# Optimization experiments

Hardware: AMD Instinct MI355X
Metric: run time of the kernel (lower is better)

Reference implementation:

```python
"""Hybrid bidirectional encoder block with parallel head groups (Hymba-style).

One layer:
  h  = RMSNorm(x)
  z  = h @ W_in                       -> [q | k | v | u] column partition
  ya = 2-D neighbourhood attention(q, k, v)   (16 heads x 64, QK-norm, 2-D rel-pos bias)
  ys = bidirectional S5 (u)           (64 channel groups x 16, 64-dim complex state per group) + GELU + GLU
  x  = x + concat(RMSNorm(ya), RMSNorm(ys)) @ W_out
  x  = x + SwiGLU(RMSNorm(x))

Inputs: x [BATCH, SEQ, D_MODEL] float32 plus per-layer parameters stacked on a leading DEPTH axis.
Output: [BATCH, SEQ, D_MODEL].
"""
import math
import jax, jax.numpy as jnp
from jax import lax

D_MODEL = 2048
BATCH = 4
SEQ = 4096
DEPTH = 1

GRID_W = 64
WIN_H = 8
WIN_W = 16
ATTN_WIDTH = D_MODEL // 2
SSM_WIDTH = D_MODEL - ATTN_WIDTH
MIX_WIDTH = ATTN_WIDTH + SSM_WIDTH
HEAD_DIM = 64
N_HEADS = ATTN_WIDTH // HEAD_DIM
SSM_GROUP_CH = 16
SSM_GROUPS = SSM_WIDTH // SSM_GROUP_CH
SSM_STATE = 64
N_DIRS = 2
D_FF = ((8 * D_MODEL + 3 * 256 - 1) // (3 * 256)) * 256
IN_WIDTH = 3 * ATTN_WIDTH + SSM_WIDTH
RMS_EPS = 1e-6
NEG_INF = -1e30


def rmsnorm(x, g):
    xf = x.astype(jnp.float32)
    y = xf * lax.rsqrt(jnp.mean(xf * xf, axis=-1, keepdims=True) + RMS_EPS)
    return (y * g.astype(jnp.float32)).astype(x.dtype)


def neighbourhood_attention(q, k, v, q_gain, k_gain, rpb):
    """q,k,v: [B, S, H, Dh]; rpb: [H, 2*WIN_H-1, 2*WIN_W-1]. Returns [B, S, H*Dh]."""
    b, s, h, dh = q.shape
    rows = s // GRID_W
    kh = min(WIN_H, rows)
    q = rmsnorm(q, q_gain)
    k = rmsnorm(k, k_gain)
    qg = q.reshape(b, rows, GRID_W, h, dh)
    kg = k.reshape(b, rows, GRID_W, h, dh)
    vg = v.reshape(b, rows, GRID_W, h, dh)
    r_idx = jnp.arange(rows)
    row_start = jnp.clip(r_idx - kh // 2, 0, rows - kh)
    key_rows = row_start[:, None] + jnp.arange(kh)[None, :]
    k_blk = kg[:, key_rows]
    v_blk = vg[:, key_rows]
    c_idx = jnp.arange(GRID_W)
    col_start = jnp.clip(c_idx - WIN_W // 2, 0, GRID_W - WIN_W)
    col_in = (c_idx[None, :] >= col_start[:, None]) & (c_idx[None, :] < col_start[:, None] + WIN_W)
    dr_idx = key_rows - r_idx[:, None] + (WIN_H - 1)
    dc_idx = jnp.clip(c_idx[None, :] - c_idx[:, None], -(WIN_W - 1), WIN_W - 1) + (WIN_W - 1)
    bias = rpb[:, dr_idx[:, None, :, None], dc_idx[None, :, None, :]].astype(jnp.float32)
    scale = 1.0 / math.sqrt(dh)
    scores = jnp.einsum('brqhd,brikhd->bhrqik', qg, k_blk).astype(jnp.float32) * scale
    scores = jnp.where(col_in[None, None, None, :, None, :], scores + bias[None], NEG_INF)
    p = jax.nn.softmax(scores.reshape(b, h, rows, GRID_W, kh * GRID_W), axis=-1)
    p = p.reshape(b, h, rows, GRID_W, kh, GRID_W).astype(v.dtype)
    out = jnp.einsum('bhrqik,brikhd->brqhd', p, v_blk)
    return out.reshape(b, s, h * dh)


def _linear_recurrence(e1, e2):
    a1, b1 = e1
    a2, b2 = e2
    return a2 * a1, a2 * b1 + b2


def s5_bidirectional(u, a_re, a_im, b_re, b_im, c_re, c_im, log_step, d_skip, w_glu, b_glu):
    """u: [B, S, SSM_WIDTH]. a_*: [2, G, P]; b_*: [2, G, P, C]; c_*: [2, G, C, P];
    log_step: [2, G]; d_skip: [SSM_WIDTH]; w_glu: [SSM_WIDTH, SSM_WIDTH]; b_glu: [SSM_WIDTH]."""
    b, s, _ = u.shape
    ug = u.astype(jnp.float32).reshape(b, s, SSM_GROUPS, SSM_GROUP_CH)
    uc = lax.complex(ug, jnp.zeros_like(ug))
    y = jnp.zeros_like(ug)
    for d in range(N_DIRS):
        lam = lax.complex(jnp.minimum(a_re[d].astype(jnp.float32), -1e-4), a_im[d].astype(jnp.float32))
        dt = jnp.exp(log_step[d].astype(jnp.float32))[:, None]
        lam_bar = jnp.exp(lam * dt)
        b_mat = lax.complex(b_re[d].astype(jnp.float32), b_im[d].astype(jnp.float32))
        b_bar = ((lam_bar - 1.0) / lam)[:, :, None] * b_mat
        c_mat = lax.complex(c_re[d].astype(jnp.float32), c_im[d].astype(jnp.float32))
        bu = jnp.einsum('bsgc,gpc->bsgp', uc, b_bar)
        a_seq = jnp.broadcast_to(lam_bar[None, None], (1, s, SSM_GROUPS, SSM_STATE))
        _, states = lax.associative_scan(_linear_recurrence, (a_seq, bu), reverse=(d == 1), axis=1)
        y = y + jnp.real(jnp.einsum('bsgp,gcp->bsgc', states, c_mat))
    y = y.reshape(b, s, SSM_WIDTH) + d_skip.astype(jnp.float32) * ug.reshape(b, s, SSM_WIDTH)
    y = jax.nn.gelu(y.astype(u.dtype))
    return y * jax.nn.sigmoid(y @ w_glu + b_glu)


def setup_inputs(seed: int = 0) -> dict:
    key = jax.random.key(seed)
    ks = jax.random.split(key, 24)
    f32 = jnp.float32
    L, G, P, C = DEPTH, SSM_GROUPS, SSM_STATE, SSM_GROUP_CH
    nrm = lambda k, shp, sc: jax.random.normal(k, shp, f32) * sc
    a_im_base = jnp.pi * jnp.arange(P, dtype=f32)
    return {
        "x": jax.random.normal(ks[0], (BATCH, SEQ, D_MODEL), f32),
        "g_mix": 1.0 + nrm(ks[1], (L, D_MODEL), 0.05),
        "w_in": nrm(ks[2], (L, D_MODEL, IN_WIDTH), D_MODEL ** -0.5),
        "q_gain": 1.0 + nrm(ks[3], (L, HEAD_DIM), 0.05),
        "k_gain": 1.0 + nrm(ks[4], (L, HEAD_DIM), 0.05),
        "rpb": nrm(ks[5], (L, N_HEADS, 2 * WIN_H - 1, 2 * WIN_W - 1), 0.5),
        "ssm_a_re": -0.5 + nrm(ks[6], (L, N_DIRS, G, P), 0.01),
        "ssm_a_im": a_im_base + nrm(ks[7], (L, N_DIRS, G, P), 0.01),
        "ssm_b_re": nrm(ks[8], (L, N_DIRS, G, P, C), (2 * C) ** -0.5),
        "ssm_b_im": nrm(ks[9], (L, N_DIRS, G, P, C), (2 * C) ** -0.5),
        "ssm_c_re": nrm(ks[10], (L, N_DIRS, G, C, P), (2 * P) ** -0.5),
        "ssm_c_im": nrm(ks[11], (L, N_DIRS, G, C, P), (2 * P) ** -0.5),
        "ssm_log_step": jax.random.uniform(ks[12], (L, N_DIRS, G), f32, math.log(1e-3), math.log(1e-1)),
        "ssm_d": nrm(ks[13], (L, SSM_WIDTH), 1.0),
        "w_glu": nrm(ks[14], (L, SSM_WIDTH, SSM_WIDTH), SSM_WIDTH ** -0.5),
        "b_glu": nrm(ks[15], (L, SSM_WIDTH), 0.02),
        "g_out_attn": 1.0 + nrm(ks[16], (L, ATTN_WIDTH), 0.05),
        "g_out_ssm": 1.0 + nrm(ks[17], (L, SSM_WIDTH), 0.05),
        "w_out": nrm(ks[18], (L, MIX_WIDTH, D_MODEL), MIX_WIDTH ** -0.5),
        "g_ffn": 1.0 + nrm(ks[19], (L, D_MODEL), 0.05),
        "w_ffn_gate": nrm(ks[20], (L, D_MODEL, D_FF), D_MODEL ** -0.5),
        "w_ffn_up": nrm(ks[21], (L, D_MODEL, D_FF), D_MODEL ** -0.5),
        "w_ffn_down": nrm(ks[22], (L, D_FF, D_MODEL), D_FF ** -0.5),
    }


def reference(x, g_mix, w_in, q_gain, k_gain, rpb, ssm_a_re, ssm_a_im, ssm_b_re, ssm_b_im,
              ssm_c_re, ssm_c_im, ssm_log_step, ssm_d, w_glu, b_glu, g_out_attn, g_out_ssm,
              w_out, g_ffn, w_ffn_gate, w_ffn_up, w_ffn_down):
    b, s, _ = x.shape
    for l in range(DEPTH):
        h = rmsnorm(x, g_mix[l])
        z = h @ w_in[l]
        q, k, v, u = jnp.split(z, [ATTN_WIDTH, 2 * ATTN_WIDTH, 3 * ATTN_WIDTH], axis=-1)
        q = q.reshape(b, s, N_HEADS, HEAD_DIM)
        k = k.reshape(b, s, N_HEADS, HEAD_DIM)
        v = v.reshape(b, s, N_HEADS, HEAD_DIM)
        ya = neighbourhood_attention(q, k, v, q_gain[l], k_gain[l], rpb[l])
        ys = s5_bidirectional(u, ssm_a_re[l], ssm_a_im[l], ssm_b_re[l], ssm_b_im[l],
                              ssm_c_re[l], ssm_c_im[l], ssm_log_step[l], ssm_d[l],
                              w_glu[l], b_glu[l])
        y = jnp.concatenate([rmsnorm(ya, g_out_attn[l]), rmsnorm(ys, g_out_ssm[l])], axis=-1)
        x = x + y @ w_out[l]
        h = rmsnorm(x, g_ffn[l])
        x = x + (jax.nn.silu(h @ w_ffn_gate[l]) * (h @ w_ffn_up[l])) @ w_ffn_down[l]
    return x
```

## Files before the change

kernel.hip:

```cpp
#include <hip/hip_runtime.h>
#include <cstdio>
#include <cstdint>

#define DUP_PHASE (-1)
#ifndef MK_N_LAUNCHES
#define MK_N_LAUNCHES 1
#endif

#define GAS __attribute__((address_space(1)))
#define LAS __attribute__((address_space(3)))
typedef unsigned short bf16_t;
typedef short bf16x8 __attribute__((ext_vector_type(8)));
typedef short s16x4 __attribute__((ext_vector_type(4)));
typedef float f32x4 __attribute__((ext_vector_type(4)));
typedef float f32x2 __attribute__((ext_vector_type(2)));
typedef unsigned u32x4 __attribute__((ext_vector_type(4)));
typedef unsigned u32x2 __attribute__((ext_vector_type(2)));
typedef int i32x4 __attribute__((ext_vector_type(4)));

constexpr int BATCH = 4, SEQ = 4096, DM = 2048, M = BATCH * SEQ;
constexpr int AW = 1024, SW = 1024, NH = 16, HD = 64, NQKV = 3 * AW, INW = 4096, DFF = 5632;
constexpr int GRIDW = 64, NROWS = SEQ / GRIDW;
constexpr int SG = 64, SC = 16, SP = 64;
constexpr int CL = 32, NCH = SEQ / CL, RCH = M / CL;
constexpr int KS5 = CL * SC + 256;
constexpr float RMS_EPS = 1e-6f;
constexpr int NPHASE = 7;

constexpr size_t MiB = 1u << 20;
constexpr size_t WS_CTL = 0, CTL_ZERO_BYTES = 65536;
constexpr size_t WS_WIN = 1 * MiB, WS_WGLU = 17 * MiB, WS_WOUT = 19 * MiB, WS_WGU = 27 * MiB, WS_WD = 71 * MiB;
constexpr size_t WS_WST = 93 * MiB, WS_KB = 109 * MiB, WS_WO = 111 * MiB, WS_LAML = 157 * MiB;
constexpr size_t WS_XN = 158 * MiB;
constexpr size_t WS_BIG = 222 * MiB;
constexpr size_t WS_A5 = WS_BIG + 96 * MiB, WS_E = WS_BIG + 144 * MiB;
constexpr size_t WS_YAYS = 398 * MiB, WS_SSQ = 462 * MiB, WS_YG = 464 * MiB, WS_WQ = WS_YG, WS_END = 496 * MiB;
constexpr size_t WS_SSQA16 = WS_SSQ, WS_SSQA = WS_SSQ + 1 * MiB, WS_SSQS4 = WS_SSQA + 65536, WS_SSQX8 = WS_SSQS4 + 4 * 65536, WS_SSQ0 = WS_SSQX8 + 8 * 65536, WS_SB = WS_SSQ0 + 65536;
static_assert(WS_SB + 2 * DFF * 4 <= WS_YG, "ssq");
constexpr int CW_BAR = 4096;
static_assert((size_t)(CW_BAR + 3456) * 4 <= CTL_ZERO_BYTES, "ctl");

constexpr int RING_BYTES = 131072;
constexpr int MISC_OFF = 143360;
constexpr int LDS_BYTES = 147456;

__device__ __forceinline__ unsigned cvt_pk_bf16(float lo, float hi) { unsigned r; asm volatile("v_cvt_pk_bf16_f32 %0, %1, %2" : "=v"(r) : "v"(lo), "v"(hi)); return r; }
__device__ __forceinline__ float bf_lo(unsigned w) { return __uint_as_float(w << 16); }
__device__ __forceinline__ float bf_hi(unsigned w) { return __uint_as_float(w & 0xffff0000u); }
__device__ __forceinline__ float fast_rcp(float x) { return __builtin_amdgcn_rcpf(x); }
__device__ __forceinline__ float fast_exp2(float x) { return __builtin_amdgcn_exp2f(x); }
__device__ __forceinline__ float sigmoidf_(float x) { return fast_rcp(1.0f + fast_exp2(-1.44269504089f * x)); }
__device__ __forceinline__ float gelu_tanh(float x) { const float t = x * (1.0f + 0.044715f * x * x); return x * fast_rcp(1.0f + fast_exp2(-2.30220818f * t)); }
__device__ __forceinline__ float wave_sum(float v) {
#pragma unroll
    for (int o = 1; o < 64; o <<= 1) v += __shfl_xor(v, o);
    return v;
}

namespace pg8 {
constexpr int BM = 256, BK = 64, HALF = 128, HTB = HALF * BK * 2, NXCD = 8, WGM = 8;
__host__ __device__ __forceinline__ int lds_byte(int r, int c) { const int st = (r >> 4) * 2 + (c >> 5), rr = r & 15, cc = c & 31, ob = rr * 64 + cc * 2; return st * 1024 + (ob ^ (((ob >> 9) & 1) << 5)); }
__host__ __device__ __forceinline__ void stage_rc(int b, int& R, int& C) { const int st = b / 1024, sb = b % 1024, swz = sb ^ (((sb >> 9) & 1) << 5); R = (st >> 1) * 16 + swz / 64; C = (st & 1) * 32 + (swz % 64) / 2; }
__host__ __device__ __forceinline__ int perm32(int rho) { const int n = rho >> 4, i = rho & 15; return 8 * (i >> 2) + 4 * n + (i & 3); }

struct Unit { int pm, pn, g, kh; };
struct Gemm { const bf16_t* A; const bf16_t* Bt; int lda, ldb, K; size_t sA, sB; const bf16_t* Bt2; };

struct StaticOrder {
    int nM, nN, nwg, G, c;
    __device__ void init(int M_, int N_, int G_, int c_) { nM = M_ / BM; nN = N_ / BM; nwg = nM * nN; G = G_; c = c_; }
    __device__ bool next(int i, Unit& u) const {
        const long L = (long)i * G + c; if (L >= nwg) return false;
        int wgid = (int)L; { const int q = nwg / NXCD, r = nwg % NXCD, xcd = wgid % NXCD, off = wgid / NXCD; wgid = (xcd < r ? xcd * (q + 1) : r * (q + 1) + (xcd - r) * q) + off; }
        const int nig = WGM * nN, gid = wgid / nig, fm = gid * WGM, gsz = (nM - fm) < WGM ? (nM - fm) : WGM;
        u.pm = fm + ((wgid % nig) % gsz); u.pn = (wgid % nig) / gsz; u.g = 0; u.kh = 0; return true;
    }
};
struct SplitKOrder {
    StaticOrder so;
    __device__ bool next(int i, Unit& u) const { if (!so.next(i >> 1, u)) return false; u.kh = i & 1; return true; }
};
struct ListOrder {
    int n; Unit u0, u1;
    __device__ bool next(int i, Unit& u) const { if (i >= n) return false; u = i == 0 ? u0 : u1; return true; }
};
struct BatchOrder {
    int nM, nN, nwg, G, c;
    __device__ void init(int nM_, int nN_, int nb, int G_, int c_) { nM = nM_; nN = nN_; nwg = nM * nN * nb; G = G_; c = c_; }
    __device__ bool next(int i, Unit& u) const {
        const long L = (long)i * G + c; if (L >= nwg) return false;
        const int l = (int)L; u.pn = l % nN; u.pm = (l / nN) % nM; u.g = (l / (nN * nM)) % SG; u.kh = 0; return true;
    }
};

__device__ __forceinline__ f32x4 mma16(bf16x8 a, bf16x8 b, f32x4 c) { return __builtin_amdgcn_mfma_f32_16x16x32_bf16(a, b, c, 0, 0, 0); }
__device__ __forceinline__ i32x4 mma16(bf16x8 a, bf16x8 b, i32x4 c) { return __builtin_amdgcn_mfma_i32_16x16x64_i8(__builtin_bit_cast(i32x4, a), __builtin_bit_cast(i32x4, b), c, 0, 0, 0); }
template <class Epi, class Sched>
__device__ __forceinline__ void gemm_phase(LAS unsigned char* lds, const Gemm g, const Sched& S, const Epi& E) {
    int tid = threadIdx.x; asm volatile("" : "+v"(tid));
    const int wid = __builtin_amdgcn_readfirstlane(tid >> 6), lane = tid & 63, wr = wid >> 2, wc = wid & 3, fr = lane & 15, fq = lane >> 4;
    const int K = g.K, nt = K / BK;
    unsigned voffA[2], voffB[2], voffT[2], voffS[2];
#pragma unroll
    for (int i = 0; i < 2; ++i) { int R, C; stage_rc(tid * 16 + i * 8192, R, C); const int Rb = Epi::PERM ? ((R & ~31) + perm32(R & 31)) : R;
        voffA[i] = (unsigned)(R * g.lda + C) * 2u; voffB[i] = (unsigned)(Rb * g.ldb + C) * 2u;
        voffT[i] = (unsigned)((((Rb >> 4) - (C >> 4) + 3) * 256 + (Rb & 15) * 16 + (C & 15)) * 2); voffS[i] = (unsigned)(Rb * 256 + C) * 2u; }
    const size_t kstep = (size_t)(BK * 2);
    const size_t hstepA = (size_t)HALF * g.lda * 2, hstepB = (size_t)HALF * g.ldb * 2;
    const unsigned ldsw = (unsigned)wid * 1024u;
    const int aoff = lds_byte(wr * 64 + fr, fq * 8), boff = lds_byte(wc * 32 + fr, fq * 8);
#define PG8_SA(b, h) (((b) * 2 + (h)) * HTB)
#define PG8_SB(b, h) ((4 + (b) * 2 + (h)) * HTB)
#define PG8_STAGE(bufoff, gbase, voff) do { _Pragma("unroll") for (int _i = 0; _i < 2; ++_i) \
        __builtin_amdgcn_global_load_lds((const unsigned*)((const char*)(gbase) + (voff)[_i]), (LAS unsigned*)(lds + (bufoff) + ldsw + _i * 8192), 16, 0, 0); } while (0)
#define PG8_LDA(dst, b, h) do { _Pragma("unroll") for (int m = 0; m < 4; ++m) _Pragma("unroll") for (int k = 0; k < 2; ++k) dst[m][k] = *(const LAS bf16x8*)(lds + PG8_SA(b, h) + aoff + m * 2048 + k * 1024); } while (0)
#define PG8_LDB(dst, b, h) do { _Pragma("unroll") for (int n = 0; n < 2; ++n) _Pragma("unroll") for (int k = 0; k < 2; ++k) dst[n][k] = *(const LAS bf16x8*)(lds + PG8_SB(b, h) + boff + n * 2048 + k * 1024); } while (0)
#define PG8_MMA(ai, bj, At, Bt) do { __builtin_amdgcn_s_setprio(1); _Pragma("unroll") for (int m = 0; m < 4; ++m) _Pragma("unroll") for (int n = 0; n < 2; ++n) _Pragma("unroll") for (int k = 0; k < 2; ++k) \
        acc[ai][bj][m][n] = mma16(Bt[n][k], At[m][k], acc[ai][bj][m][n]); __builtin_amdgcn_s_setprio(0); } while (0)
#define PG8_WAIT_V(n) asm volatile("s_waitcnt vmcnt(" #n ")" ::: "memory")
#define PG8_WAIT_L(n) asm volatile("s_waitcnt lgkmcnt(" #n ")" ::: "memory")
#define PG8_BAR __builtin_amdgcn_s_barrier()
// ... 173 lines not shown
            for (int m = 0; m < 4; ++m)
#pragma unroll
                for (int bj = 0; bj < 2; ++bj) yv[m][bj] = *(const u32x4*)(Yg + (size_t)(u.pm * BM + ai * HALF + wr * 64 + m * 16 + fr) * SW + c8b + bj * HALF);
#pragma unroll
            for (int m = 0; m < 4; ++m) { const int row = u.pm * BM + ai * HALF + wr * 64 + m * 16 + fr; float ss = 0.f;
#pragma unroll
                for (int bj = 0; bj < 2; ++bj) { const int c8 = c8b + bj * HALF; const u32x4 y = yv[m][bj];
                    const f32x4 a0 = acc[ai][bj][m][0] + bv[bj][0], a1 = acc[ai][bj][m][1] + bv[bj][1];
                    f32x4 v0, v1;
                    { const unsigned yw[4] = {y.x, y.y, y.z, y.w};
#pragma unroll
                      for (int hf = 0; hf < 4; ++hf) { const f32x2 av = hf < 2 ? (f32x2){a0[2 * hf], a0[2 * hf + 1]} : (f32x2){a1[2 * hf - 4], a1[2 * hf - 3]};
                          const f32x2 t = av * -1.44269504089f; f32x2 ev; ev.x = fast_exp2(t.x); ev.y = fast_exp2(t.y);
                          const f32x2 dv = ev + 1.0f; f32x2 rv; rv.x = fast_rcp(dv.x); rv.y = fast_rcp(dv.y);
                          const f32x2 yv = (f32x2){bf_lo(yw[hf]), bf_hi(yw[hf])} * rv;
                          if (hf < 2) { v0[2 * hf] = yv.x; v0[2 * hf + 1] = yv.y; } else { v1[2 * hf - 4] = yv.x; v1[2 * hf - 3] = yv.y; } } }
#pragma unroll
                    for (int e = 0; e < 4; ++e) ss += v0[e] * v0[e] + v1[e] * v1[e];
                    *(u32x4*)(YAYS + (size_t)row * DM + AW + c8) = pack8(v0, v1); }
                ss += __shfl_xor(ss, 16); ss += __shfl_xor(ss, 32);
                if (fq == 0) X[(ai * HALF + wr * 64 + m * 16 + fr) * 4 + wc] = ss; }
            asm volatile("" ::: "memory"); }
        asm volatile("s_waitcnt lgkmcnt(0)" ::: "memory"); __builtin_amdgcn_s_barrier(); asm volatile("" ::: "memory");
        if (wc == 0 && fq == 0) {
#pragma unroll
            for (int ai = 0; ai < 2; ++ai)
#pragma unroll
                for (int m = 0; m < 4; ++m) { const int rl = ai * HALF + wr * 64 + m * 16 + fr; const f32x4 p = *(const LAS f32x4*)(X + rl * 4);
                    ssq4[(size_t)u.pn * M + u.pm * BM + rl] = (p[0] + p[1]) + (p[2] + p[3]); } }
    }
};
struct EpiRes1 {
    static constexpr bool PERM = true, KSPLIT = true, TOEP = false; typedef f32x4 acc_t;
    const bf16_t* xb; bf16_t* XB; const float* ssqa; const float* ssqs4; float* ssqx8; LAS float* X;
    __device__ __forceinline__ void operator()(f32x4 (&acc)[2][2][4][2], const Unit& u, int wr, int wc, int fr, int fq) const {
        if (u.kh == 0) {
#pragma unroll
        for (int ai = 0; ai < 2; ++ai)
#pragma unroll
            for (int m = 0; m < 4; ++m) { const int row = u.pm * BM + ai * HALF + wr * 64 + m * 16 + fr;
                const float sq = (ssqs4[row] + ssqs4[M + row]) + (ssqs4[2 * M + row] + ssqs4[3 * M + row]);
                const float ra = __builtin_amdgcn_rsqf(ssqa[row] * (1.0f / AW) + RMS_EPS), rs = __builtin_amdgcn_rsqf(sq * (1.0f / SW) + RMS_EPS), f = ra * fast_rcp(rs);
#pragma unroll
                for (int bj = 0; bj < 2; ++bj)
#pragma unroll
                    for (int n = 0; n < 2; ++n) acc[ai][bj][m][n] *= f; }
        return; }
        float rsv[2][4];
#pragma unroll
        for (int ai = 0; ai < 2; ++ai)
#pragma unroll
            for (int m = 0; m < 4; ++m) { const int row = u.pm * BM + ai * HALF + wr * 64 + m * 16 + fr;
                const float sq = (ssqs4[row] + ssqs4[M + row]) + (ssqs4[2 * M + row] + ssqs4[3 * M + row]); rsv[ai][m] = __builtin_amdgcn_rsqf(sq * (1.0f / SW) + RMS_EPS); }
#pragma unroll
        for (int am = 0; am < 4; ++am) { const int ai = am >> 1, mb = (am & 1) * 2;
            u32x4 xv[2][2];
#pragma unroll
            for (int mm = 0; mm < 2; ++mm)
#pragma unroll
                for (int bj = 0; bj < 2; ++bj) xv[mm][bj] = *(const u32x4*)(xb + (size_t)(u.pm * BM + ai * HALF + wr * 64 + (mb + mm) * 16 + fr) * DM + u.pn * BM + bj * HALF + wc * 32 + 8 * fq);
#pragma unroll
            for (int mm = 0; mm < 2; ++mm) { const int m = mb + mm; const int row = u.pm * BM + ai * HALF + wr * 64 + m * 16 + fr; float ss = 0.f; const float rs = rsv[ai][m];
#pragma unroll
                for (int bj = 0; bj < 2; ++bj) { const size_t off = (size_t)row * DM + u.pn * BM + bj * HALF + wc * 32 + 8 * fq;
                    const u32x4 x4 = xv[mm][bj]; f32x4 x0, x1; x0[0] = bf_lo(x4.x); x0[1] = bf_hi(x4.x); x0[2] = bf_lo(x4.y); x0[3] = bf_hi(x4.y); x1[0] = bf_lo(x4.z); x1[1] = bf_hi(x4.z); x1[2] = bf_lo(x4.w); x1[3] = bf_hi(x4.w);
                    const f32x4 v0 = x0 + acc[ai][bj][m][0] * rs, v1 = x1 + acc[ai][bj][m][1] * rs;
#pragma unroll
                    for (int e = 0; e < 4; ++e) ss += v0[e] * v0[e] + v1[e] * v1[e];
                    *(u32x4*)(XB + off) = pack8(v0, v1); }
                ss += __shfl_xor(ss, 16); ss += __shfl_xor(ss, 32);
                if (fq == 0) X[(ai * HALF + wr * 64 + m * 16 + fr) * 4 + wc] = ss; }
            asm volatile("" ::: "memory"); }
        asm volatile("s_waitcnt lgkmcnt(0)" ::: "memory"); __builtin_amdgcn_s_barrier(); asm volatile("" ::: "memory");
        if (wc == 0 && fq == 0) {
#pragma unroll
            for (int ai = 0; ai < 2; ++ai)
#pragma unroll
                for (int m = 0; m < 4; ++m) { const int rl = ai * HALF + wr * 64 + m * 16 + fr; const f32x4 p = *(const LAS f32x4*)(X + rl * 4);
                    ssqx8[(size_t)u.pn * M + u.pm * BM + rl] = (p[0] + p[1]) + (p[2] + p[3]); } }
    }
};
struct EpiSwiGLU {
    static constexpr bool PERM = true, KSPLIT = false, TOEP = false; typedef i32x4 acc_t;
    bf16_t* H; const LAS float* FA; const float* sb; mutable float rsv[2][4]; mutable int cpm;
    __device__ __forceinline__ void operator()(i32x4 (&acc)[2][2][4][2], const Unit& u, int wr, int wc, int fr, int fq) const {
        if (u.pm != cpm) { cpm = u.pm;
#pragma unroll
        for (int ai = 0; ai < 2; ++ai)
#pragma unroll
            for (int m = 0; m < 4; ++m) rsv[ai][m] = FA[ai * HALF + wr * 64 + m * 16 + fr]; }
        const float* sp = sb + u.pn * BM + wc * 32 + 8 * fq;
        const f32x4 sg0 = *(const f32x4*)sp, sg1 = *(const f32x4*)(sp + 4), su0 = *(const f32x4*)(sp + HALF), su1 = *(const f32x4*)(sp + HALF + 4);
#pragma unroll
        for (int ai = 0; ai < 2; ++ai)
#pragma unroll
            for (int m = 0; m < 4; ++m) { const int row = u.pm * BM + ai * HALF + wr * 64 + m * 16 + fr; const float rs = rsv[ai][m];
                f32x4 hv[2];
#pragma unroll
                for (int n = 0; n < 2; ++n) { const f32x4 sg = (n == 0 ? sg0 : sg1) * rs, su = (n == 0 ? su0 : su1) * rs;
#pragma unroll
                    for (int hf = 0; hf < 2; ++hf) { const f32x2 ga = (f32x2){(float)acc[ai][0][m][n][2 * hf] * sg[2 * hf], (float)acc[ai][0][m][n][2 * hf + 1] * sg[2 * hf + 1]};
                        const f32x2 ua = (f32x2){(float)acc[ai][1][m][n][2 * hf] * su[2 * hf], (float)acc[ai][1][m][n][2 * hf + 1] * su[2 * hf + 1]};
                        const f32x2 t = ga * -1.44269504089f; f32x2 ev; ev.x = fast_exp2(t.x); ev.y = fast_exp2(t.y);
                        const f32x2 dv = ev + 1.0f; f32x2 rv; rv.x = fast_rcp(dv.x); rv.y = fast_rcp(dv.y);
                        const f32x2 hh = (ga * ua) * rv; hv[n][2 * hf] = hh.x; hv[n][2 * hf + 1] = hh.y; } }
                *(u32x4*)(H + (size_t)row * DFF + u.pn * HALF + wc * 32 + 8 * fq) = pack8(hv[0], hv[1]); }
    }
};
struct EpiRes2 {
    static constexpr bool PERM = true, KSPLIT = false, TOEP = false; typedef f32x4 acc_t;
    float* out; const bf16_t* XB;
    __device__ __forceinline__ void operator()(f32x4 (&acc)[2][2][4][2], const Unit& u, int wr, int wc, int fr, int fq) const {
#pragma unroll
        for (int ai = 0; ai < 2; ++ai) {
            u32x4 xb[4][2];
#pragma unroll
            for (int m = 0; m < 4; ++m)
#pragma unroll
                for (int bj = 0; bj < 2; ++bj) xb[m][bj] = *(const u32x4*)(XB + (size_t)(u.pm * BM + ai * HALF + wr * 64 + m * 16 + fr) * DM + u.pn * BM + wc * 32 + 8 * fq + bj * HALF);
#pragma unroll
            for (int m = 0; m < 4; ++m) { const size_t roff = (size_t)(u.pm * BM + ai * HALF + wr * 64 + m * 16 + fr) * DM + u.pn * BM + wc * 32 + 8 * fq;
#pragma unroll
                for (int bj = 0; bj < 2; ++bj) { const size_t off = roff + bj * HALF; const u32x4 x4 = xb[m][bj];
                    f32x4 v0, v1; v0[0] = bf_lo(x4.x); v0[1] = bf_hi(x4.x); v0[2] = bf_lo(x4.y); v0[3] = bf_hi(x4.y); v1[0] = bf_lo(x4.z); v1[1] = bf_hi(x4.z); v1[2] = bf_lo(x4.w); v1[3] = bf_hi(x4.w);
                    *(f32x4*)(out + off) = v0 + acc[ai][bj][m][0]; *(f32x4*)(out + off + 4) = v1 + acc[ai][bj][m][1]; } }
            asm volatile("" ::: "memory"); }
    }
};
}

#define RLX_AGENT __ATOMIC_RELAXED, __HIP_MEMORY_SCOPE_AGENT
#define XB_TMO      128
#define XB_XCNT(j)  (256  + 64 * (j))
#define XB_XSUB(j)  (1280 + 64 * (j))
#define XB_XGEN(j)  (2304 + 64 * (j))
#define XB_TOP      3328
#define XB_TOPGEN   3392
#define XCD_BAR_WORDS 3456
#define XB_SPIN_CAP (1u << 24)
__device__ __forceinline__ unsigned xb_ld(unsigned* p)              { return __hip_atomic_load(p, __ATOMIC_RELAXED, __HIP_MEMORY_SCOPE_AGENT); }
__device__ __forceinline__ unsigned xb_add(unsigned* p, unsigned v) { return __hip_atomic_fetch_add(p, v, __ATOMIC_RELAXED, __HIP_MEMORY_SCOPE_AGENT); }
__device__ __forceinline__ unsigned xb_xcc_id() { return (unsigned)__builtin_amdgcn_s_getreg((3 << 11) | 20) & 0xFu; }
#define XB_SPIN(cond, bar) do { unsigned _sp = 0; while (cond) { __builtin_amdgcn_s_sleep(1); \
    if ((++_sp & 255u) == 0u) { if (xb_ld(&(bar)[XB_TMO])) break; if (_sp > XB_SPIN_CAP) { atomicAdd(&(bar)[XB_TMO], 1u); break; } } } } while (0)
struct XcdBarrier { unsigned* bar; unsigned x; volatile LAS unsigned* st; };
__device__ __forceinline__ XcdBarrier xcd_barrier_post(unsigned* bar, volatile LAS unsigned* st) {
    XcdBarrier b; b.bar = bar; b.x = xb_xcc_id(); b.st = st;
    if (threadIdx.x == 0) (void)xb_add(&bar[XB_XCNT(b.x)], 1u);
    return b;
}
__device__ __forceinline__ void xcd_barrier_complete(unsigned* bar, unsigned x, unsigned& nloc, unsigned& nx) {
    const unsigned G = gridDim.x * gridDim.y * gridDim.z;
    unsigned sum, cnt, mine, sp = 0u;
    for (;;) {
        sum = 0u; cnt = 0u; mine = 0u;
#pragma unroll
        for (unsigned j = 0; j < 16; ++j) { const unsigned c = xb_ld(&bar[XB_XCNT(j)]); sum += c; cnt += (c > 0u) ? 1u : 0u; mine = (j == x) ? c : mine; }
        if (sum == G) break;
        __builtin_amdgcn_s_sleep(1);
        if ((++sp & 255u) == 0u) { if (xb_ld(&bar[XB_TMO])) break; if (sp > XB_SPIN_CAP) { atomicAdd(&bar[XB_TMO], 1u); break; } }
    }
    nloc = mine > 0u ? mine : 1u; nx = cnt > 0u ? cnt : 1u;
}
__device__ __forceinline__ void xcd_barrier(const XcdBarrier& b) {
    asm volatile("s_waitcnt vmcnt(0)" ::: "memory");
    __syncthreads();
    if (threadIdx.x == 0) {
        unsigned* bar = b.bar;
        __builtin_amdgcn_s_waitcnt(0);
        unsigned nloc = b.st[0], nx = b.st[1];
        if (nloc == 0u) { xcd_barrier_complete(bar, b.x, nloc, nx); b.st[0] = nloc; b.st[1] = nx; }
        const unsigned old = xb_add(&bar[XB_XSUB(b.x)], 1u);
        const unsigned gen = old / nloc;
// ... 236 lines not shown
            LAS unsigned char* buf = lds + (st & 1) * ABUF2;
            { const unsigned ld_ = st < 4 ? ldstK : ldstV;
#pragma unroll
              for (int rr = 0; rr < 2; ++rr) { *(LAS u32x4*)(buf + rr * ABUF + ld_) = R[st & 3][rr * 2]; *(LAS u32x4*)(buf + rr * ABUF + AHEAD + ld_) = R[st & 3][rr * 2 + 1]; } }
            if (st + 3 < 8) ATT_LOAD((st + 3) & 3, kcur, st + 3); else ATT_LOAD((st + 3) & 3, knxt, st + 3 - 8);
            asm volatile("s_waitcnt lgkmcnt(0)" ::: "memory"); __builtin_amdgcn_s_barrier(); asm volatile("" ::: "memory");
            if (st == 0) { nitem = __builtin_amdgcn_readfirstlane((int)MISC[21]); const int ni_ = nitem >= 0 ? nitem : item; knxt = ATT_BASE(ni_); }
#pragma unroll
            for (int rr = 0; rr < 2; ++rr) {
                const LAS unsigned char* hb = buf + rr * ABUF + hsel * AHEAD;
                if (st < 4) {
                    const int kr = 2 * st + rr;
#pragma unroll
                    for (int t = 0; t < 2; ++t) {
                        const LAS unsigned char* kp = hb + (wb + 16 * t + ql) * KROW + g4 * 16;
                        const bf16x8 k0 = *(const LAS bf16x8*)kp, k1 = *(const LAS bf16x8*)(kp + 64);
                        f32x4 acc = (f32x4){0.f, 0.f, 0.f, 0.f};
                        acc = __builtin_amdgcn_mfma_f32_16x16x32_bf16(k0, Qf[0], acc, 0, 0, 0);
                        acc = __builtin_amdgcn_mfma_f32_16x16x32_bf16(k1, Qf[1], acc, 0, 0, 0);
#pragma unroll
                        for (int e = 0; e < 4; ++e) { const int ck = wb + 16 * t + 4 * g4 + e;
                            const float bias = bl[kr * 31 + 16 * t + e];
                            acc[e] = (ck >= cs && ck < cs + 16) ? acc[e] + bias : -1e30f; }
                        S[kr][t] = acc; }
                } else {
                    const int kr = 2 * (st - 4) + rr;
                    const LAS unsigned char* rp = hb + (wb + 4 * g4 + ((lane & 15) >> 2)) * AROW + (lane & 3) * 8;
#pragma unroll
                    for (int dt = 0; dt < 4; ++dt) {
                        const s16x4 lo = __builtin_amdgcn_ds_read_tr16_b64_v4i16((LAS s16x4*)(rp + dt * 32));
                        const s16x4 hi = __builtin_amdgcn_ds_read_tr16_b64_v4i16((LAS s16x4*)(rp + 16 * AROW + dt * 32));
                        const bf16x8 av = (bf16x8){lo[0], lo[1], lo[2], lo[3], hi[0], hi[1], hi[2], hi[3]};
                        O[dt] = __builtin_amdgcn_mfma_f32_16x16x32_bf16(av, Pf[kr], O[dt], 0, 0, 0); }
                }
            }
            if (st == 3) {
#pragma unroll
                for (int k2 = 0; k2 < 8; ++k2) { f32x4 p0, p1;
#pragma unroll
                    for (int e = 0; e < 4; ++e) { p0[e] = fast_exp2(S[k2][0][e]); p1[e] = fast_exp2(S[k2][1][e]); sum += p0[e] + p1[e]; }
                    Pf[k2] = __builtin_bit_cast(bf16x8, pg8::pack8(p0, p1)); }
                sum += __shfl_xor(sum, 16); sum += __shfl_xor(sum, 32);
            }
        }
        const float inv = fast_rcp(sum); float ssq_acc = 0.f;
        bf16_t* op = YAYS + tq * DM + 64 * h + 4 * g4;
#pragma unroll
        for (int dt = 0; dt < 4; ++dt) { const f32x4 o = O[dt] * inv; ssq_acc += (o[0] * o[0] + o[1] * o[1]) + (o[2] * o[2] + o[3] * o[3]);
            u32x2 w; w.x = cvt_pk_bf16(o[0], o[1]); w.y = cvt_pk_bf16(o[2], o[3]); *(u32x2*)(op + 16 * dt) = w; }
        ssq_acc += __shfl_xor(ssq_acc, 16); ssq_acc += __shfl_xor(ssq_acc, 32);
        if (g4 == 0) ssqa16[tq * 16 + h] = ssq_acc;
        item = nitem;
    }
#undef ATT_FETCH
#undef ATT_BASE
#undef ATT_SRC2
#undef ATT_LOAD
#undef ATT_UN
#undef ATT_HP
}

__device__ __forceinline__ void scan_chain(const Args& a, int g, int pm, int tid) {
    asm volatile("" : "+v"(tid));
    if (tid >= 256) return;
    const float* E = (const float*)(a.ws + WS_E); bf16_t* A5 = (bf16_t*)(a.ws + WS_A5); const f32x2* LAML = (const f32x2*)(a.ws + WS_LAML);
    const int p = tid & 63, d = (tid >> 6) & 1, b = 2 * pm + (tid >> 7);
    const f32x2 lam = LAML[(g * 2 + d) * SP + p];
    float xr = 0.f, xi = 0.f;
    const size_t R0 = (size_t)g * RCH + b * NCH;
#pragma unroll 1
    for (int rd = 0; rd < NCH / 32; ++rd) { float er[32], ei[32];
#pragma unroll
        for (int j = 0; j < 32; ++j) { const int kk = rd * 32 + j, k = d == 0 ? kk : NCH - 1 - kk; const float* ep = E + (R0 + k) * 256 + d * 128 + p; er[j] = ep[0]; ei[j] = ep[64]; }
#pragma unroll
        for (int j = 0; j < 32; ++j) { const int kk = rd * 32 + j, k = d == 0 ? kk : NCH - 1 - kk;
            bf16_t* ap = A5 + (R0 + k) * KS5 + 512 + d * 128 + p; ap[0] = (bf16_t)(cvt_pk_bf16(xr, 0.f) & 0xffffu); ap[64] = (bf16_t)(cvt_pk_bf16(xi, 0.f) & 0xffffu);
            const float nr = lam.x * xr - lam.y * xi + er[j], ni = lam.x * xi + lam.y * xr + ei[j]; xr = nr; xi = ni; } }
}

__device__ __forceinline__ unsigned pack_i8x4(float a, float b, float c, float d) {
    const int ia = (int)__builtin_rintf(a), ib = (int)__builtin_rintf(b), ic = (int)__builtin_rintf(c), id = (int)__builtin_rintf(d);
    return (unsigned)(ia & 255) | ((unsigned)(ib & 255) << 8) | ((unsigned)(ic & 255) << 16) | ((unsigned)id << 24);
}
__device__ __forceinline__ float quant_row_2048(const bf16_t* src, unsigned char* dst, int lane) {
    const u32x4* sp = (const u32x4*)(src + 32 * lane); u32x4 w[4];
#pragma unroll
    for (int j = 0; j < 4; ++j) w[j] = sp[j];
    float v[32]; float mx = 0.f;
#pragma unroll
    for (int j = 0; j < 4; ++j) { v[8 * j + 0] = bf_lo(w[j].x); v[8 * j + 1] = bf_hi(w[j].x); v[8 * j + 2] = bf_lo(w[j].y); v[8 * j + 3] = bf_hi(w[j].y);
        v[8 * j + 4] = bf_lo(w[j].z); v[8 * j + 5] = bf_hi(w[j].z); v[8 * j + 6] = bf_lo(w[j].w); v[8 * j + 7] = bf_hi(w[j].w); }
#pragma unroll
    for (int e = 0; e < 32; ++e) mx = fmaxf(mx, fabsf(v[e]));
#pragma unroll
    for (int o = 1; o < 64; o <<= 1) mx = fmaxf(mx, __shfl_xor(mx, o));
    mx = fmaxf(mx, 1e-20f);
    const float inv = 127.0f / mx;
    u32x4 q0, q1;
    q0.x = pack_i8x4(v[0] * inv, v[1] * inv, v[2] * inv, v[3] * inv); q0.y = pack_i8x4(v[4] * inv, v[5] * inv, v[6] * inv, v[7] * inv);
    q0.z = pack_i8x4(v[8] * inv, v[9] * inv, v[10] * inv, v[11] * inv); q0.w = pack_i8x4(v[12] * inv, v[13] * inv, v[14] * inv, v[15] * inv);
    q1.x = pack_i8x4(v[16] * inv, v[17] * inv, v[18] * inv, v[19] * inv); q1.y = pack_i8x4(v[20] * inv, v[21] * inv, v[22] * inv, v[23] * inv);
    q1.z = pack_i8x4(v[24] * inv, v[25] * inv, v[26] * inv, v[27] * inv); q1.w = pack_i8x4(v[28] * inv, v[29] * inv, v[30] * inv, v[31] * inv);
    u32x4* dp = (u32x4*)(dst + 32 * lane); dp[0] = q0; dp[1] = q1;
    return mx * (1.0f / 127.0f);
}

__global__ void __launch_bounds__(512, 2) hymba_fwd(Args args) {
    extern __shared__ __attribute__((aligned(16))) unsigned char lds_raw[];
    LAS unsigned char* lds = (LAS unsigned char*)lds_raw;
    volatile LAS unsigned* MISC = (volatile LAS unsigned*)(lds + MISC_OFF);
    const int tid = threadIdx.x;
    const int G = gridDim.x; const int bx = blockIdx.x; const int vcu = (G % 8 == 0) ? (bx % 8) * (G / 8) + bx / 8 : bx;
    unsigned char* ws = args.ws;
    unsigned* ctl = (unsigned*)(ws + WS_CTL);
    for (int u = tid; u < (LDS_BYTES - MISC_OFF) / 4; u += 512) MISC[u] = 0u;
    __syncthreads();
    XcdBarrier bar; bar.bar = ctl + CW_BAR; bar.x = 0; bar.st = nullptr;
    if (MK_N_LAUNCHES == 1) bar = xcd_barrier_post(ctl + CW_BAR, MISC + 8);
    const int lo = args.ph_lo, hi = args.ph_hi;
#define IN(k) (lo <= (k) && (k) < hi)
#define SEAM(k) do { if (IN(k) && IN((k) + 1)) xcd_barrier(bar); } while (0)
    bf16_t* WIN = (bf16_t*)(ws + WS_WIN); bf16_t* WGLU = (bf16_t*)(ws + WS_WGLU); bf16_t* WOUT = (bf16_t*)(ws + WS_WOUT); bf16_t* WGU = (bf16_t*)(ws + WS_WGU); bf16_t* WD = (bf16_t*)(ws + WS_WD);
    bf16_t* WST = (bf16_t*)(ws + WS_WST); bf16_t* KBT = (bf16_t*)(ws + WS_KB); bf16_t* WOT = (bf16_t*)(ws + WS_WO);
    bf16_t* XN = (bf16_t*)(ws + WS_XN); bf16_t* YG = (bf16_t*)(ws + WS_YG); bf16_t* XB = (bf16_t*)(ws + WS_XN);
    bf16_t* QKV = (bf16_t*)(ws + WS_BIG); bf16_t* A5 = (bf16_t*)(ws + WS_A5); float* E = (float*)(ws + WS_E); bf16_t* HB = (bf16_t*)(ws + WS_BIG);
    bf16_t* YAYS = (bf16_t*)(ws + WS_YAYS);
    float* ssqa16 = (float*)(ws + WS_SSQA16); float* ssqa = (float*)(ws + WS_SSQA); float* ssqs4 = (float*)(ws + WS_SSQS4); float* ssqx8 = (float*)(ws + WS_SSQX8);
    LAS float* XL = (LAS float*)(lds + RING_BYTES);

#define REP(k) _Pragma("unroll") for (int rep_ = (DUP_PHASE == (k)) ? 0 : 1; rep_ < 2; ++rep_)
#define ALPHA ((rep_ == 0 && args.dup >= 0) ? 0.0f : 1.0f)
    if (IN(0)) { REP(0) { p0_prologue(args, lds, vcu, G, tid); __syncthreads(); } SEAM(0); }
    if (IN(1)) {
        pg8::Gemm g{XN, WIN, DM, DM, DM, 0, 0, nullptr}; pg8::StaticOrder S; S.init(M, INW, G, bx);
        pg8::EpiZ Ep{QKV, A5, args.in[I_QG], args.in[I_KG], XL, (const float*)(ws + WS_SSQ0)};
        REP(1) pg8::gemm_phase(lds, g, S, Ep);
        SEAM(1);
    }
    if (IN(2)) {
        for (int cidx = bx; cidx < 2 * SG; cidx += G) { const int g_ = cidx >> 1, pm_ = cidx & 1;
            { pg8::Gemm g{A5, WST, KS5, 512, 512, (size_t)RCH * KS5, (size_t)256 * 512, nullptr}; pg8::ListOrder S; S.n = 1; S.u0.pm = pm_; S.u0.pn = 0; S.u0.g = g_; S.u0.kh = 0; S.u1 = S.u0;
              pg8::EpiE Ep{E};
              pg8::gemm_phase(lds, g, S, Ep); }
            asm volatile("s_waitcnt vmcnt(0)" ::: "memory"); __syncthreads();
            scan_chain(args, g_, pm_, tid);
            asm volatile("s_waitcnt vmcnt(0)" ::: "memory"); __syncthreads();
            { pg8::Gemm g{A5, KBT, KS5, KS5, KS5, (size_t)RCH * KS5, 0, WOT}; pg8::ListOrder S; S.n = 2; S.u0.pm = pm_; S.u0.pn = 0; S.u0.g = g_; S.u0.kh = 0; S.u1 = S.u0; S.u1.pn = 1;
              pg8::EpiS5Out Ep{YG};
              pg8::gemm_phase(lds, g, S, Ep); }
        }
        __syncthreads();
        attn_phase(args, lds, MISC, vcu, G, bx < 2 * SG ? 1 : 0, tid);
        SEAM(2);
    }
    if (IN(3)) {
        pg8::Gemm g{YG, WGLU, SW, SW, SW, 0, 0, nullptr}; pg8::StaticOrder S; S.init(M, SW, G, bx);
        for (int t = vcu * 512 + tid; t < M; t += G * 512) { const f32x4* p = (const f32x4*)(ssqa16 + (size_t)t * 16); const f32x4 s0 = p[0], s1 = p[1], s2 = p[2], s3 = p[3];
            const f32x4 sv = (s0 + s1) + (s2 + s3); ssqa[t] = (sv[0] + sv[1]) + (sv[2] + sv[3]); }
        REP(3) { pg8::EpiGlu Ep{YG, args.in[I_BGLU], YAYS, ssqs4, XL}; pg8::gemm_phase(lds, g, S, Ep); }
        SEAM(3);
    }
    if (IN(4)) {
        { const int wave_ = __builtin_amdgcn_readfirstlane(tid >> 6), lane_ = tid & 63; float* sbp = (float*)(ws + WS_SB);
          for (int row = vcu * 8 + wave_; row < 2 * DFF; row += G * 8) { const float sc = quant_row_2048(WGU + (size_t)row * DM, ws + WS_WQ + (size_t)row * DM, lane_); if (lane_ == 0) sbp[row] = sc; } }
        pg8::Gemm g{YAYS, WOUT, DM, DM, AW, 0, 0, nullptr}; pg8::SplitKOrder S; S.so.init(M, DM, G, bx);
        REP(4) { pg8::EpiRes1 Ep{XN, XB, ssqa, ssqs4, ssqx8, XL}; pg8::gemm_phase(lds, g, S, Ep); }
        SEAM(4);
    }
    if (IN(5)) {
        pg8::Gemm g{(const bf16_t*)(ws + WS_YAYS), (const bf16_t*)(ws + WS_WQ), DM / 2, DM / 2, DM / 2, 0, 0, nullptr}; pg8::StaticOrder S; S.init(M, 2 * DFF, G, bx);
        { pg8::Unit u0; LAS float* FA = XL + 2048;
          if (S.next(0, u0)) { const int wave_ = __builtin_amdgcn_readfirstlane(tid >> 6), lane_ = tid & 63;
            for (int rl = wave_; rl < 256; rl += 8) { const int row = u0.pm * 256 + rl;
                const float sc = quant_row_2048(XB + (size_t)row * DM, ws + WS_YAYS + (size_t)row * DM, lane_);
                float sq = 0.f;
#pragma unroll
                for (int t = 0; t < 8; ++t) sq += ssqx8[(size_t)t * M + row];
                if (lane_ == 0) FA[rl] = sc * __builtin_amdgcn_rsqf(sq * (1.0f / DM) + RMS_EPS); } }
          asm volatile("s_waitcnt vmcnt(0) lgkmcnt(0)" ::: "memory"); __syncthreads();
          pg8::EpiSwiGLU Ep{HB, FA, (const float*)(ws + WS_SB), {{0.f, 0.f, 0.f, 0.f}, {0.f, 0.f, 0.f, 0.f}}, -1};
          pg8::gemm_phase(lds, g, S, Ep); }
        SEAM(5);
    }
    if (IN(6)) {
        pg8::Gemm g{HB, WD, DFF, DFF, DFF, 0, 0, nullptr}; pg8::StaticOrder S; S.init(M, DM, G, bx);
        REP(6) { pg8::EpiRes2 Ep{args.out, XB}; pg8::gemm_phase(lds, g, S, Ep); }
    }
#undef IN
#undef SEAM
}

extern "C" void kernel_launch(void* const* d_in, const int* in_sizes, int n_in, void* d_out, int out_size, void* d_ws, size_t ws_size, hipStream_t stream) {
    static int grid = 0;
    if (grid == 0) {
        if (n_in != 23 || in_sizes[0] != M * DM || out_size != M * DM || ws_size < WS_END) { fprintf(stderr, "kernel_launch: unexpected shapes (n_in %d, in0 %d, out %d, ws %zu < %zu)\n", n_in, n_in > 0 ? in_sizes[0] : -1, out_size, ws_size, (size_t)WS_END); grid = -1; return; }
        int dev = 0, cus = 0, per_cu = 0;
        if (hipGetDevice(&dev) != hipSuccess || hipDeviceGetAttribute(&cus, hipDeviceAttributeMultiprocessorCount, dev) != hipSuccess) { grid = -1; return; }
        if (hipFuncSetAttribute((const void*)hymba_fwd, hipFuncAttributeMaxDynamicSharedMemorySize, LDS_BYTES) != hipSuccess) { fprintf(stderr, "kernel_launch: hipFuncSetAttribute failed\n"); grid = -1; return; }
        if (hipOccupancyMaxActiveBlocksPerMultiprocessor(&per_cu, (const void*)hymba_fwd, 512, LDS_BYTES) != hipSuccess || per_cu < 1) { fprintf(stderr, "kernel_launch: occupancy query says %d blocks per CU\n", per_cu); (void)hipGetLastError(); per_cu = 1; }
        grid = cus;
    }
    if (grid < 0) return;
    (void)hipMemsetAsync((char*)d_ws + WS_CTL, 0, CTL_ZERO_BYTES, stream);
    Args a{}; a.dup = DUP_PHASE;
    for (int i = 0; i < 23; ++i) a.in[i] = (const float*)d_in[i];
    a.out = (float*)d_out; a.ws = (unsigned char*)d_ws;
    if (MK_N_LAUNCHES == 1) {
        a.ph_lo = 0; a.ph_hi = NPHASE; a.li = 0;
        void* kargs[] = {&a};
        const hipError_t le = hipLaunchCooperativeKernel((const void*)hymba_fwd, dim3(grid), dim3(512), kargs, LDS_BYTES, stream);
        if (le != hipSuccess) fprintf(stderr, "kernel_launch: cooperative launch failed: %s (grid %d)\n", hipGetErrorString(le), grid);
    } else {
        for (int li = 0; li < NPHASE; ++li) { a.ph_lo = li; a.ph_hi = li + 1; a.li = li; hipLaunchKernelGGL(hymba_fwd, dim3(grid), dim3(512), LDS_BYTES, stream, a); }
    }
}
```

Before: 1.229 ms.

## Quantize FFN activations grid-wide before SwiGLU GEMM and batch row loads

The per-row int8 quantization of the residual activations before the gate/up GEMM used to be done by each block only for its first M-tile, with scales kept in LDS. It now runs as a grid-strided pass over all rows, writes the scales to a global workspace buffer, and a grid barrier separates it from the GEMM. The epilogue reads the scales from global memory by row. The quantize helper is also split into load and finish steps, so several rows' loads (three for weights, four for activations) are in flight before any is processed, raising memory-level parallelism. The trade-off is an extra grid-wide barrier and global reads of the scales in the epilogue.

```diff
diff --git a/kernel.hip b/kernel.hip
--- a/kernel.hip
+++ b/kernel.hip
@@ -35,8 +35,8 @@
 constexpr size_t WS_BIG = 222 * MiB;
 constexpr size_t WS_A5 = WS_BIG + 96 * MiB, WS_E = WS_BIG + 144 * MiB;
 constexpr size_t WS_YAYS = 398 * MiB, WS_SSQ = 462 * MiB, WS_YG = 464 * MiB, WS_WQ = WS_YG, WS_END = 496 * MiB;
-constexpr size_t WS_SSQA16 = WS_SSQ, WS_SSQA = WS_SSQ + 1 * MiB, WS_SSQS4 = WS_SSQA + 65536, WS_SSQX8 = WS_SSQS4 + 4 * 65536, WS_SSQ0 = WS_SSQX8 + 8 * 65536, WS_SB = WS_SSQ0 + 65536;
-static_assert(WS_SB + 2 * DFF * 4 <= WS_YG, "ssq");
+constexpr size_t WS_SSQA16 = WS_SSQ, WS_SSQA = WS_SSQ + 1 * MiB, WS_SSQS4 = WS_SSQA + 65536, WS_SSQX8 = WS_SSQS4 + 4 * 65536, WS_SSQ0 = WS_SSQX8 + 8 * 65536, WS_SB = WS_SSQ0 + 65536, WS_FAX = WS_SB + 65536;
+static_assert(2 * DFF * 4 <= 65536 && WS_FAX + 65536 <= WS_YG, "ssq");
 constexpr int CW_BAR = 4096;
 static_assert((size_t)(CW_BAR + 3456) * 4 <= CTL_ZERO_BYTES, "ctl");
 
@@ -376,13 +376,13 @@
 };
 struct EpiSwiGLU {
     static constexpr bool PERM = true, KSPLIT = false, TOEP = false; typedef i32x4 acc_t;
-    bf16_t* H; const LAS float* FA; const float* sb; mutable float rsv[2][4]; mutable int cpm;
+    bf16_t* H; const float* FA; const float* sb; mutable float rsv[2][4]; mutable int cpm;
     __device__ __forceinline__ void operator()(i32x4 (&acc)[2][2][4][2], const Unit& u, int wr, int wc, int fr, int fq) const {
         if (u.pm != cpm) { cpm = u.pm;
 #pragma unroll
         for (int ai = 0; ai < 2; ++ai)
 #pragma unroll
-            for (int m = 0; m < 4; ++m) rsv[ai][m] = FA[ai * HALF + wr * 64 + m * 16 + fr]; }
+            for (int m = 0; m < 4; ++m) rsv[ai][m] = FA[u.pm * BM + ai * HALF + wr * 64 + m * 16 + fr]; }
         const float* sp = sb + u.pn * BM + wc * 32 + 8 * fq;
         const f32x4 sg0 = *(const f32x4*)sp, sg1 = *(const f32x4*)(sp + 4), su0 = *(const f32x4*)(sp + HALF), su1 = *(const f32x4*)(sp + HALF + 4);
 #pragma unroll
@@ -785,26 +785,26 @@
     const int ia = (int)__builtin_rintf(a), ib = (int)__builtin_rintf(b), ic = (int)__builtin_rintf(c), id = (int)__builtin_rintf(d);
     return (unsigned)(ia & 255) | ((unsigned)(ib & 255) << 8) | ((unsigned)(ic & 255) << 16) | ((unsigned)id << 24);
 }
-__device__ __forceinline__ float quant_row_2048(const bf16_t* src, unsigned char* dst, int lane) {
-    const u32x4* sp = (const u32x4*)(src + 32 * lane); u32x4 w[4];
-#pragma unroll
-    for (int j = 0; j < 4; ++j) w[j] = sp[j];
-    float v[32]; float mx = 0.f;
-#pragma unroll
-    for (int j = 0; j < 4; ++j) { v[8 * j + 0] = bf_lo(w[j].x); v[8 * j + 1] = bf_hi(w[j].x); v[8 * j + 2] = bf_lo(w[j].y); v[8 * j + 3] = bf_hi(w[j].y);
-        v[8 * j + 4] = bf_lo(w[j].z); v[8 * j + 5] = bf_hi(w[j].z); v[8 * j + 6] = bf_lo(w[j].w); v[8 * j + 7] = bf_hi(w[j].w); }
-#pragma unroll
-    for (int e = 0; e < 32; ++e) mx = fmaxf(mx, fabsf(v[e]));
+struct QRow { u32x4 w[4]; };
+__device__ __forceinline__ void quant_row_load(QRow& r, const bf16_t* src, int lane) {
+    const u32x4* sp = (const u32x4*)(src + 32 * lane);
+#pragma unroll
+    for (int j = 0; j < 4; ++j) r.w[j] = sp[j];
+}
+__device__ __forceinline__ float quant_row_finish(const QRow& r, unsigned char* dst, int lane) {
+    float mx = 0.f;
+#pragma unroll
+    for (int j = 0; j < 4; ++j) { const u32x4 w = r.w[j];
+        mx = fmaxf(fmaxf(fmaxf(mx, fmaxf(fabsf(bf_lo(w.x)), fabsf(bf_hi(w.x)))), fmaxf(fabsf(bf_lo(w.y)), fabsf(bf_hi(w.y)))), fmaxf(fmaxf(fabsf(bf_lo(w.z)), fabsf(bf_hi(w.z))), fmaxf(fabsf(bf_lo(w.w)), fabsf(bf_hi(w.w))))); }
 #pragma unroll
     for (int o = 1; o < 64; o <<= 1) mx = fmaxf(mx, __shfl_xor(mx, o));
     mx = fmaxf(mx, 1e-20f);
     const float inv = 127.0f / mx;
-    u32x4 q0, q1;
-    q0.x = pack_i8x4(v[0] * inv, v[1] * inv, v[2] * inv, v[3] * inv); q0.y = pack_i8x4(v[4] * inv, v[5] * inv, v[6] * inv, v[7] * inv);
-    q0.z = pack_i8x4(v[8] * inv, v[9] * inv, v[10] * inv, v[11] * inv); q0.w = pack_i8x4(v[12] * inv, v[13] * inv, v[14] * inv, v[15] * inv);
-    q1.x = pack_i8x4(v[16] * inv, v[17] * inv, v[18] * inv, v[19] * inv); q1.y = pack_i8x4(v[20] * inv, v[21] * inv, v[22] * inv, v[23] * inv);
-    q1.z = pack_i8x4(v[24] * inv, v[25] * inv, v[26] * inv, v[27] * inv); q1.w = pack_i8x4(v[28] * inv, v[29] * inv, v[30] * inv, v[31] * inv);
-    u32x4* dp = (u32x4*)(dst + 32 * lane); dp[0] = q0; dp[1] = q1;
+    unsigned q[8];
+#pragma unroll
+    for (int j = 0; j < 4; ++j) { const u32x4 w = r.w[j];
+        q[2 * j] = pack_i8x4(bf_lo(w.x) * inv, bf_hi(w.x) * inv, bf_lo(w.y) * inv, bf_hi(w.y) * inv); q[2 * j + 1] = pack_i8x4(bf_lo(w.z) * inv, bf_hi(w.z) * inv, bf_lo(w.w) * inv, bf_hi(w.w) * inv); }
+    u32x4* dp = (u32x4*)(dst + 32 * lane); dp[0] = (u32x4){q[0], q[1], q[2], q[3]}; dp[1] = (u32x4){q[4], q[5], q[6], q[7]};
     return mx * (1.0f / 127.0f);
 }
 
@@ -865,23 +865,32 @@
     }
     if (IN(4)) {
         { const int wave_ = __builtin_amdgcn_readfirstlane(tid >> 6), lane_ = tid & 63; float* sbp = (float*)(ws + WS_SB);
-          for (int row = vcu * 8 + wave_; row < 2 * DFF; row += G * 8) { const float sc = quant_row_2048(WGU + (size_t)row * DM, ws + WS_WQ + (size_t)row * DM, lane_); if (lane_ == 0) sbp[row] = sc; } }
+          const int gw_ = vcu * 8 + wave_, ngw_ = G * 8;
+          for (int r0 = gw_; r0 < 2 * DFF; r0 += 3 * ngw_) { QRow qr[3];
+#pragma unroll
+            for (int i = 0; i < 3; ++i) { const int row = r0 + i * ngw_; if (row < 2 * DFF) quant_row_load(qr[i], WGU + (size_t)row * DM, lane_); }
+#pragma unroll
+            for (int i = 0; i < 3; ++i) { const int row = r0 + i * ngw_; if (row < 2 * DFF) { const float sc = quant_row_finish(qr[i], ws + WS_WQ + (size_t)row * DM, lane_); if (lane_ == 0) sbp[row] = sc; } } } }
         pg8::Gemm g{YAYS, WOUT, DM, DM, AW, 0, 0, nullptr}; pg8::SplitKOrder S; S.so.init(M, DM, G, bx);
         REP(4) { pg8::EpiRes1 Ep{XN, XB, ssqa, ssqs4, ssqx8, XL}; pg8::gemm_phase(lds, g, S, Ep); }
         SEAM(4);
     }
     if (IN(5)) {
         pg8::Gemm g{(const bf16_t*)(ws + WS_YAYS), (const bf16_t*)(ws + WS_WQ), DM / 2, DM / 2, DM / 2, 0, 0, nullptr}; pg8::StaticOrder S; S.init(M, 2 * DFF, G, bx);
-        { pg8::Unit u0; LAS float* FA = XL + 2048;
-          if (S.next(0, u0)) { const int wave_ = __builtin_amdgcn_readfirstlane(tid >> 6), lane_ = tid & 63;
-            for (int rl = wave_; rl < 256; rl += 8) { const int row = u0.pm * 256 + rl;
-                const float sc = quant_row_2048(XB + (size_t)row * DM, ws + WS_YAYS + (size_t)row * DM, lane_);
-                float sq = 0.f;
-#pragma unroll
-                for (int t = 0; t < 8; ++t) sq += ssqx8[(size_t)t * M + row];
-                if (lane_ == 0) FA[rl] = sc * __builtin_amdgcn_rsqf(sq * (1.0f / DM) + RMS_EPS); } }
-          asm volatile("s_waitcnt vmcnt(0) lgkmcnt(0)" ::: "memory"); __syncthreads();
-          pg8::EpiSwiGLU Ep{HB, FA, (const float*)(ws + WS_SB), {{0.f, 0.f, 0.f, 0.f}, {0.f, 0.f, 0.f, 0.f}}, -1};
+        { const int wave_ = __builtin_amdgcn_readfirstlane(tid >> 6), lane_ = tid & 63; float* fax = (float*)(ws + WS_FAX);
+          for (int rb = vcu * 64 + wave_ * 8; rb < M; rb += G * 64) {
+#pragma unroll 1
+            for (int h = 0; h < 2; ++h) { QRow qr[4];
+#pragma unroll
+                for (int i = 0; i < 4; ++i) quant_row_load(qr[i], XB + (size_t)(rb + 4 * h + i) * DM, lane_);
+#pragma unroll
+                for (int i = 0; i < 4; ++i) { const int row = rb + 4 * h + i; const float sc = quant_row_finish(qr[i], ws + WS_YAYS + (size_t)row * DM, lane_);
+                    float sq = 0.f;
+#pragma unroll
+                    for (int t = 0; t < 8; ++t) sq += ssqx8[(size_t)t * M + row];
+                    if (lane_ == 0) fax[row] = sc * __builtin_amdgcn_rsqf(sq * (1.0f / DM) + RMS_EPS); } } } }
+        if (MK_N_LAUNCHES == 1) xcd_barrier(bar);
+        { pg8::EpiSwiGLU Ep{HB, (const float*)(ws + WS_FAX), (const float*)(ws + WS_SB), {{0.f, 0.f, 0.f, 0.f}, {0.f, 0.f, 0.f, 0.f}}, -1};
           pg8::gemm_phase(lds, g, S, Ep); }
         SEAM(5);
     }
```

Measured after the change: 1.214 ms. About the same (-1.2%).
